# Optimization experiments

Measured on AMD Instinct MI355X. Metric: run time of the kernel, lower is better.

## Reference

```python
import math
import jax, jax.numpy as jnp
from jax import lax
import numpy as np

D_MODEL = 1024
BATCH = 16
SEQ = 256
DEPTH = 2
DEC_BATCH = 4
DEC_SEQ = 2048
PAST_LEN = 512

GRID_W = 64
GROUP_W = D_MODEL // 4
HEAD_DIM = 64
MLA_HEADS = GROUP_W // HEAD_DIM
MLA_NOPE = 64
MLA_ROPE = 32
MLA_VDIM = HEAD_DIM
MLA_KV_RANK = 128
MLA_QK = MLA_NOPE + MLA_ROPE
SWA_HEADS = GROUP_W // HEAD_DIM
SWA_KV_HEADS = 2
SWA_HD = HEAD_DIM
SWA_WINDOW = 128
SWA_BLOCK = 128
GDN_HEADS = GROUP_W // HEAD_DIM
GDN_DK = HEAD_DIM
GDN_DV = HEAD_DIM
GDN_CONV = 3
GDN_CHUNK = 64
HY_WIDTH = GROUP_W
HY_ORDER = 2
HY_CONV = 3
HY_BANDS = 8
HY_EMB = 1 + 2 * HY_BANDS
HY_FF = 64
D_FF = 4 * D_MODEL
Q_BLOCK = 128
ROPE_BASE = 10000.0
EPS = 1e-6
F32 = jnp.float32
IN_SIZES = (MLA_HEADS * MLA_QK, MLA_KV_RANK, MLA_ROPE,
            SWA_HEADS * SWA_HD, SWA_KV_HEADS * SWA_HD, SWA_KV_HEADS * SWA_HD,
            GDN_HEADS * (2 * GDN_DK + GDN_DV), GDN_HEADS * GDN_DV, 2 * GDN_HEADS, 2 * GDN_HEADS,
            (HY_ORDER + 1) * HY_WIDTH)
IN_COLS = sum(IN_SIZES)
SPLIT_POINTS = tuple(int(s) for s in np.cumsum(IN_SIZES)[:-1])


def rms_norm(x, g):
    xf = x.astype(F32)
    y = xf * lax.rsqrt(jnp.mean(xf * xf, axis=-1, keepdims=True) + EPS)
    return (y * g.astype(F32)).astype(x.dtype)


def l2norm(x):
    xf = x.astype(F32)
    return xf * lax.rsqrt(jnp.sum(xf * xf, axis=-1, keepdims=True) + EPS)


def axial_rope_angles(row, col, dim):
    n_freq = dim // 4
    inv = ROPE_BASE ** (-jnp.arange(n_freq, dtype=F32) / n_freq)
    ang = jnp.concatenate([row.astype(F32)[:, None] * inv, col.astype(F32)[:, None] * inv], axis=-1)
    return jnp.cos(ang), jnp.sin(ang)


def apply_rope(x, cs):
    cos, sin = cs
    xf = x.astype(F32)
    x1, x2 = xf[..., 0::2], xf[..., 1::2]
    c = cos[None, :, None, :]
    s = sin[None, :, None, :]
    return jnp.stack([x1 * c - x2 * s, x1 * s + x2 * c], axis=-1).reshape(x.shape).astype(x.dtype)


def softmax_with_sink(s, sink):
    m = jnp.maximum(jnp.max(s, axis=-1, keepdims=True), sink)
    p = jnp.exp(s - m)
    return p / (jnp.sum(p, axis=-1, keepdims=True) + jnp.exp(sink - m))


def dense_attention(q, k, v, scale, sink):
    B, Lq, H, dq = q.shape
    Hkv = k.shape[2]
    G = H // Hkv
    nb = Lq // Q_BLOCK
    qb = jnp.moveaxis(q.reshape(B, nb, Q_BLOCK, Hkv, G, dq), 1, 0)

    def one_block(qi):
        s = jnp.einsum('bqhgd,bshd->bhgqs', qi, k, preferred_element_type=F32) * scale
        if sink is None:
            p = jax.nn.softmax(s, axis=-1)
        else:
            p = softmax_with_sink(s, sink.astype(F32).reshape(1, Hkv, G, 1, 1))
        return jnp.einsum('bhgqs,bshd->bqhgd', p.astype(v.dtype), v)

    o = lax.map(one_block, qb)
    return jnp.moveaxis(o, 0, 1).reshape(B, Lq, H, v.shape[-1])


def banded_attention(q, k, v, k_ctx, v_ctx, sink):
    B, L, H, d = q.shape
    Hkv = k.shape[2]
    G = H // Hkv
    W = SWA_BLOCK
    nb = L // W
    pad = ((0, 0), (W, W), (0, 0), (0, 0))
    kp = jnp.pad(k, pad)
    vp = jnp.pad(v, pad)
    idx = jnp.arange(nb)[:, None] * W + jnp.arange(3 * W)[None, :]
    kb = kp[:, idx]
    vb = vp[:, idx]
    qb = q.reshape(B, nb, W, Hkv, G, d)
    scale = d ** -0.5
    s_loc = jnp.einsum('bnqhgd,bnshd->bnhgqs', qb, kb, preferred_element_type=F32) * scale
    qpos = jnp.arange(L).reshape(nb, W)
    kpos = idx - W
    valid = (kpos[:, None, :] >= 0) & (kpos[:, None, :] < L) & (jnp.abs(qpos[:, :, None] - kpos[:, None, :]) <= SWA_WINDOW)
    s_loc = jnp.where(valid[None, :, None, None], s_loc, -jnp.inf)
    s_ctx = jnp.einsum('bnqhgd,bshd->bnhgqs', qb, k_ctx, preferred_element_type=F32) * scale
    s = jnp.concatenate([s_loc, s_ctx], axis=-1)
    p = softmax_with_sink(s, sink.astype(F32).reshape(1, 1, Hkv, G, 1, 1)).astype(v.dtype)
    o = (jnp.einsum('bnhgqs,bnshd->bnqhgd', p[..., :3 * W], vb)
         + jnp.einsum('bnhgqs,bshd->bnqhgd', p[..., 3 * W:], v_ctx))
    return o.reshape(B, L, H, d)


def short_conv(x, w):
    K, C = w.shape
    return lax.conv_general_dilated(x, w.astype(x.dtype)[:, None, :], window_strides=(1,),
                                    padding=[(K // 2, K // 2)],
                                    dimension_numbers=('NWC', 'WIO', 'NWC'),
                                    feature_group_count=C)


def gated_delta_chunked(q, k, v, g_log, beta, s0):
    B, L, H, dk = k.shape
    dv = v.shape[-1]
    C = GDN_CHUNK
    n = L // C
    f = lambda t: t.astype(F32).reshape(B, n, C, H, -1).transpose(1, 0, 3, 2, 4)
    q_, k_, v_ = f(q), f(k), f(v)
    g_ = g_log.astype(F32).reshape(B, n, C, H).transpose(1, 0, 3, 2)
    b_ = beta.astype(F32).reshape(B, n, C, H).transpose(1, 0, 3, 2)
    decay = jnp.cumsum(g_, axis=-1)
    tri = jnp.tril(jnp.ones((C, C), dtype=bool))
    tri_strict = jnp.tril(jnp.ones((C, C), dtype=bool), -1)
    diff = decay[..., :, None] - decay[..., None, :]
    gam = jnp.where(tri, jnp.exp(jnp.where(tri, diff, 0.0)), 0.0)
    kb = k_ * b_[..., None]
    a = jnp.where(tri_strict, jnp.einsum('nbhcd,nbhsd->nbhcs', kb, k_) * gam, 0.0)
    rhs = jnp.concatenate([v_ * b_[..., None], kb * jnp.exp(decay)[..., None]], axis=-1)
    sol = lax.linalg.triangular_solve(a + jnp.eye(C, dtype=F32), rhs, left_side=True, lower=True,
                                      unit_diagonal=True)
    u_v, w = sol[..., :dv], sol[..., dv:]
    attn_qk = jnp.einsum('nbhcd,nbhsd->nbhcs', q_, k_) * gam
    q_dec = q_ * jnp.exp(decay)[..., None]
    k_tail = k_ * jnp.exp(decay[..., -1:] - decay)[..., None]
    tail = jnp.exp(decay[..., -1])

    def step(S, xs):
        uv_c, w_c, aqk_c, qd_c, kt_c, tl_c = xs
        u = uv_c - jnp.einsum('bhck,bhkv->bhcv', w_c, S)
        o = jnp.einsum('bhck,bhkv->bhcv', qd_c, S) + jnp.einsum('bhcs,bhsv->bhcv', aqk_c, u)
        S = S * tl_c[..., None, None] + jnp.einsum('bhck,bhcv->bhkv', kt_c, u)
        return S, o

    s_final, o = lax.scan(step, s0.astype(F32), (u_v, w, attn_qk, q_dec, k_tail, tail))
    return o.transpose(1, 0, 3, 2, 4).reshape(B, L, H, dv), s_final


def gdn_mixer(gqkv, gz, ga, gb, P, s0_f, s0_b):
    B, L, _ = gqkv.shape
    qkv = jax.nn.silu(short_conv(gqkv, P['gdn_conv']))
    q, k, v = jnp.split(qkv, 3, axis=-1)
    q = l2norm(q.reshape(B, L, GDN_HEADS, GDN_DK)) * (GDN_DK ** -0.5)
    k = l2norm(k.reshape(B, L, GDN_HEADS, GDN_DK))
    v = v.reshape(B, L, GDN_HEADS, GDN_DV)
    a = ga.reshape(B, L, 2, GDN_HEADS).astype(F32)
    b = gb.reshape(B, L, 2, GDN_HEADS).astype(F32)
    g_log = -jnp.exp(P['gdn_a_log'].astype(F32)) * jax.nn.softplus(a + P['gdn_dt_bias'].astype(F32))
    beta = jax.nn.sigmoid(b)
    o_f, s_f = gated_delta_chunked(q, k, v, g_log[:, :, 0], beta[:, :, 0], s0_f)
    flip = lambda t: jnp.flip(t, axis=1)
    o_b, s_b = gated_delta_chunked(flip(q), flip(k), flip(v), flip(g_log[:, :, 1]), flip(beta[:, :, 1]), s0_b)
    o = o_f + flip(o_b)
    o = rms_norm(o, P['gdn_norm']) * jax.nn.silu(gz.reshape(B, L, GDN_HEADS, GDN_DV).astype(F32))
    return o.reshape(B, L, GDN_HEADS * GDN_DV), s_f, s_b


def hyena_filters(L, P):
    t = jnp.arange(L, dtype=F32)
    t01 = t / max(L - 1, 1)
    w = 2.0 * math.pi * t / L
    bands = jnp.linspace(1e-4, HY_BANDS - 1, HY_BANDS, dtype=F32)
    feats = jnp.concatenate([t01[:, None], jnp.cos(w[:, None] * bands), -jnp.sin(w[:, None] * bands)], axis=-1)
    freq = P['hy_freq'].astype(F32)
    h = jnp.sin(freq[0] * (feats @ P['hy_w1'].astype(F32) + P['hy_b1'].astype(F32)))
    h = jnp.sin(freq[1] * (h @ P['hy_w2'].astype(F32) + P['hy_b2'].astype(F32)))
    h = h @ P['hy_w3'].astype(F32)
    dist = jnp.abs(t - (L // 2)) / (L / 2)
    h = h * jnp.exp(-dist[:, None] * jnp.abs(P['hy_decay'].astype(F32)))
    return jnp.transpose(h.reshape(L, HY_ORDER, HY_WIDTH), (1, 0, 2))


def long_conv_centred(u, h, bias):
    L = u.shape[1]
    uf = jnp.fft.rfft(u.astype(F32), n=2 * L, axis=1)
    hf = jnp.fft.rfft(h, n=2 * L, axis=0)
    y = jnp.fft.irfft(uf * hf[None], n=2 * L, axis=1)[:, L // 2: L // 2 + L]
    return y + u.astype(F32) * bias.astype(F32)


def hyena_mixer(hu, P):
    L = hu.shape[1]
    u = short_conv(hu, P['hy_conv'])
    v, x1, x2 = jnp.split(u.astype(F32), 3, axis=-1)
    filt = hyena_filters(L, P)
    z = x1 * long_conv_centred(v, filt[0], P['hy_bias'][0])
    return x2 * long_conv_centred(z, filt[1], P['hy_bias'][1])


def project(h, w_in):
    return jnp.split(jnp.einsum('bld,de->ble', h, w_in), SPLIT_POINTS, axis=-1)


def mla_expand(ckv, kpe, w_ukv):
    B, L, _ = ckv.shape
    kv = jnp.einsum('blr,re->ble', ckv, w_ukv).reshape(B, L, MLA_HEADS, MLA_NOPE + MLA_VDIM)
    k = jnp.concatenate([kv[..., :MLA_NOPE], jnp.broadcast_to(kpe[:, :, None, :], (B, L, MLA_HEADS, MLA_ROPE))], axis=-1)
    return k, kv[..., MLA_NOPE:]


def merge_heads(o_a, o_b, o_c, o_d, w_out, dtype):
    B, L = o_a.shape[:2]
# ... rest of the reference not shown
```

## Files before the change

### kernel.hip

```cpp
#include <hip/hip_runtime.h>
#include <hip/hip_cooperative_groups.h>
#include <cstdio>
#include <cstdint>
namespace cg = cooperative_groups;

typedef unsigned short bf16_t;
typedef short bf16x8 __attribute__((ext_vector_type(8)));
typedef float f32x4 __attribute__((ext_vector_type(4)));

#define NT 512
#define EPSV 1e-6f

constexpr int D = 1024, TC = 4096, TL = 8192, T = TC + TL, INC = 2864, INCP = 3072, DFF = 4096;
enum { I_XP = 0, I_XS, I_CCKV, I_CKPE, I_CSK, I_CSV, I_STATE, I_C, I_CCTX, I_WADA, I_BADA, I_GPREMIX, I_GPOSTMIX, I_GPREMLP, I_GPOSTMLP,
       I_WIN, I_WOUT, I_KVNORM, I_WUKV, I_SINK, I_GCONV, I_GALOG, I_GDT, I_GNORM, I_HCONV, I_HW1, I_HB1, I_HW2, I_HB2, I_HW3, I_HFREQ,
       I_HDECAY, I_HBIAS, I_W1, I_W2, N_IN };
constexpr int C_MQ = 0, C_CKV = 384, C_KPE = 512, C_SQ = 544, C_SK = 800, C_SV = 928, C_GQKV = 1056, C_GZ = 1824, C_GA = 2080, C_GB = 2088, C_HU = 2096;
constexpr size_t O_YP = 0, O_YS = (size_t)TC * D, O_CKV = (size_t)T * D, O_KPE = O_CKV + 16 * 2 * 256 * 128, O_SK = O_KPE + 16 * 2 * 256 * 32,
                 O_SV = O_SK + 16 * 2 * 256 * 128, O_ST = O_SV + 16 * 2 * 256 * 128;

constexpr size_t al(size_t x) { return (x + 255) & ~(size_t)255; }
constexpr size_t W_WIN = 0;
constexpr size_t W_WOUT = W_WIN + al((size_t)2 * INCP * D * 2);
constexpr size_t W_W1 = W_WOUT + al((size_t)2 * D * D * 2);
// ... 42 lines not shown
constexpr size_t W_OVL_END = W_GW + al((size_t)1536 * 4096 * 2);
static_assert(W_OVL_END <= W_CKVN, "overlay overflow");
constexpr size_t W_OP = W_PROJ;
static_assert(W_OP + (size_t)T * D * 4 <= W_CKVN, "OP overflow");
constexpr size_t W_HID = W_BIG;
constexpr size_t W_M = W_HID + al((size_t)T * DFF * 2);
constexpr size_t W_END = (W_M + (size_t)T * D * 4) > W_MIX_END ? (W_M + (size_t)T * D * 4) : W_MIX_END;
static_assert(W_END <= (size_t)256 * 1024 * 1024, "workspace overflow");

struct KP {
    const float* in[N_IN];
    float* out;
    unsigned char* ws;
    int ph_lo, ph_hi;
    int tid, pad;
    int zoff, pad2;
};

__device__ __forceinline__ const float* pin(const KP& p, int i) {
    const char* kp = (const char*)__builtin_amdgcn_kernarg_segment_ptr();
    return *(const float* const*)(kp + i * 8 + p.zoff);
}
__device__ __forceinline__ float bf2f(bf16_t v) { return __uint_as_float(((unsigned)v) << 16); }
__device__ __forceinline__ bf16_t f2bf(float f) {
    unsigned u = __float_as_uint(f);
    u += 0x7fffu + ((u >> 16) & 1u);
    return (bf16_t)(u >> 16);
}
__device__ __forceinline__ float wave_sum(float v) {
#pragma unroll
    for (int o = 32; o > 0; o >>= 1) v += __shfl_xor(v, o);
// ... 726 lines not shown
}


__device__ __forceinline__ float xmax16(float v) { auto r = __builtin_amdgcn_permlane16_swap(__float_as_uint(v), __float_as_uint(v), false, false); return fmaxf(__uint_as_float(r[0]), __uint_as_float(r[1])); }
__device__ __forceinline__ float xmax32(float v) { auto r = __builtin_amdgcn_permlane32_swap(__float_as_uint(v), __float_as_uint(v), false, false); return fmaxf(__uint_as_float(r[0]), __uint_as_float(r[1])); }
__device__ __forceinline__ float xsum16(float v) { auto r = __builtin_amdgcn_permlane16_swap(__float_as_uint(v), __float_as_uint(v), false, false); return __uint_as_float(r[0]) + __uint_as_float(r[1]); }
__device__ __forceinline__ float xsum32(float v) { auto r = __builtin_amdgcn_permlane32_swap(__float_as_uint(v), __float_as_uint(v), false, false); return __uint_as_float(r[0]) + __uint_as_float(r[1]); }
typedef short s16x4 __attribute__((ext_vector_type(4)));
#define LDS_AS __attribute__((address_space(3)))
template <int TYPE  >
__device__ __forceinline__ void attn_unit(const KP& p, int l, bool lat, int b, int h, int qb, unsigned char* lds) {
    constexpr int NKS = TYPE == 0 ? 3 : 2;
    constexpr int KSTR = TYPE == 0 ? 208 : 144;
    constexpr int VSTR = 160;
    constexpr int KT = 128, MT = KT / 16;
    constexpr int KBUF = KT * KSTR, VBUF = KT * VSTR;
    const int tid = p.tid, wid = tid >> 6, lane = tid & 63, fr = lane & 15, g = lane >> 4;
    const int L = lat ? 2048 : 256, seq0 = lat ? TC + b * 2048 : b * 256;
    const int q0 = qb * 128;
    const int tql = q0 + wid * 16 + fr;
    const int hk = h >> 1;
    bf16x8 qf[NKS];
    {
        const bf16_t* qp = TYPE == 0 ? wsp<bf16_t>(p, W_QMLA) + (size_t)(seq0 + tql) * 384 + h * 96 : wsp<bf16_t>(p, W_QSWA) + (size_t)(seq0 + tql) * 256 + h * 64;
#pragma unroll
        for (int ks = 0; ks < NKS; ks++) qf[ks] = *(const bf16x8*)(qp + ks * 32 + g * 8);
    }
    const float sc2 = (TYPE == 0 ? 0.10206207261596577f : 0.125f) * 1.4426950408889634f;
    float m2 = TYPE == 0 ? -1e30f : pin(p, I_SINK)[l * 4 + h] * 1.4426950408889634f;
    float lsum = (TYPE == 1 && g == 0) ? 1.f : 0.f;
    f32x4 oacc[4];
#pragma unroll
    for (int i = 0; i < 4; i++) oacc[i] = (f32x4){0.f, 0.f, 0.f, 0.f};
    int j0 = 0, j1 = L;
    if (TYPE == 1 && lat) { j0 = q0 - 128; if (j0 < 0) j0 = 0; j1 = q0 + 256; if (j1 > L) j1 = L; }
    const int nt0 = (j1 - j0) / KT, nt = nt0 + (lat ? 512 / KT : 0);
    uint4 ra0, ra1, ra2, ra3, ra4, rb0, rb1, rb2, rb3, rb4;
    auto tile_ptrs = [&](int it, const bf16_t*& kb, int& kstr, const bf16_t*& pb, const bf16_t*& vb, int& vstr) __attribute__((always_inline)) {
        if (it < nt0) {
            const size_t t0 = (size_t)seq0 + j0 + it * KT;
            if (TYPE == 0) { kb = wsp<bf16_t>(p, W_KVX) + t0 * 512 + h * 128; kstr = 512; pb = wsp<bf16_t>(p, W_KPE) + t0 * 32; vb = kb + 64; vstr = 512; }
            else { kb = wsp<bf16_t>(p, W_KSWA) + t0 * 128 + hk * 64; kstr = 128; pb = nullptr; vb = wsp<bf16_t>(p, W_VSWA) + t0 * 128 + hk * 64; vstr = 128; }
        } else {
            const size_t t0 = (size_t)l * 2048 + b * 512 + (it - nt0) * KT;
            if (TYPE == 0) { kb = wsp<bf16_t>(p, W_KVC) + t0 * 512 + h * 128; kstr = 512; pb = wsp<bf16_t>(p, W_KPEC) + t0 * 32; vb = kb + 64; vstr = 512; }
            else { kb = wsp<bf16_t>(p, W_KSWC) + t0 * 128 + hk * 64; kstr = 128; pb = nullptr; vb = wsp<bf16_t>(p, W_VSWC) + t0 * 128 + hk * 64; vstr = 128; }
        }
    };
#define ATT_GLOAD(R0, R1, R2, R3, R4, it_) do { const bf16_t* kb_; const bf16_t* pb_; const bf16_t* vb_; int ks_, vs_; tile_ptrs((it_), kb_, ks_, pb_, vb_, vs_); \
        R0 = *(const uint4*)(kb_ + (size_t)(tid >> 3) * ks_ + (tid & 7) * 8); R1 = *(const uint4*)(kb_ + (size_t)(64 + (tid >> 3)) * ks_ + (tid & 7) * 8); \
        R2 = *(const uint4*)(vb_ + (size_t)(tid >> 3) * vs_ + (tid & 7) * 8); R3 = *(const uint4*)(vb_ + (size_t)(64 + (tid >> 3)) * vs_ + (tid & 7) * 8); \
        if (TYPE == 0) R4 = *(const uint4*)(pb_ + (size_t)(tid >> 2) * 32 + (tid & 3) * 8); } while (0)
#define ATT_LSTORE(R0, R1, R2, R3, R4, buf_) do { unsigned char* kd_ = lds + (buf_) * (KBUF + VBUF); unsigned char* vd_ = kd_ + KBUF; \
        *(uint4*)(kd_ + (tid >> 3) * KSTR + (tid & 7) * 16) = R0; *(uint4*)(kd_ + (64 + (tid >> 3)) * KSTR + (tid & 7) * 16) = R1; \
        *(uint4*)(vd_ + (tid >> 3) * VSTR + (tid & 7) * 16) = R2; *(uint4*)(vd_ + (64 + (tid >> 3)) * VSTR + (tid & 7) * 16) = R3; \
        if (TYPE == 0) *(uint4*)(kd_ + (tid >> 2) * KSTR + 128 + (tid & 3) * 16) = R4; } while (0)
    auto compute_tile = [&](int it) __attribute__((always_inline)) {
        const unsigned char* kd = lds + (it & 1) * (KBUF + VBUF);
        const unsigned char* vd = kd + KBUF;
        f32x4 sacc[MT];
#pragma unroll
        for (int mt = 0; mt < MT; mt++) sacc[mt] = (f32x4){0.f, 0.f, 0.f, 0.f};
#pragma unroll
        for (int ks = 0; ks < NKS; ks++)
#pragma unroll
            for (int mt = 0; mt < MT; mt++) {
                bf16x8 a = *(const bf16x8*)(kd + (mt * 16 + fr) * KSTR + ks * 64 + g * 16);
                sacc[mt] = __builtin_amdgcn_mfma_f32_16x16x32_bf16(a, qf[ks], sacc[mt], 0, 0, 0);
            }
        float mx = -3e38f;
        const bool domask = (TYPE == 1) && lat && (it < nt0);
        const int jbase = j0 + it * KT + 4 * g;
#pragma unroll
        for (int mt = 0; mt < MT; mt++)
#pragma unroll
            for (int r = 0; r < 4; r++) {
                float s = sacc[mt][r] * sc2;
                if (domask) { int dlt = tql - (jbase + mt * 16 + r); if (dlt > 128 || dlt < -128) s = -1e30f; }
                sacc[mt][r] = s;
                mx = fmaxf(mx, s);
            }
        mx = xmax16(mx);
        mx = xmax32(mx);
        const float mn = fmaxf(m2, mx);
        const float alpha = __builtin_amdgcn_exp2f(m2 - mn);
        m2 = mn;
        float ps = 0.f;
#pragma unroll
        for (int mt = 0; mt < MT; mt++)
#pragma unroll
            for (int r = 0; r < 4; r++) { float pv = __builtin_amdgcn_exp2f(sacc[mt][r] - mn); sacc[mt][r] = pv; ps += pv; }
        lsum = lsum * alpha + ps;
#pragma unroll
        for (int i = 0; i < 4; i++) oacc[i] *= alpha;
        bf16x8 pf[MT / 2];
#pragma unroll
        for (int s = 0; s < MT / 2; s++) {
            union { unsigned u[4]; bf16x8 v; } cv;
            cv.u[0] = pg8::cvt_pk_bf16(sacc[2 * s][0], sacc[2 * s][1]); cv.u[1] = pg8::cvt_pk_bf16(sacc[2 * s][2], sacc[2 * s][3]);
            cv.u[2] = pg8::cvt_pk_bf16(sacc[2 * s + 1][0], sacc[2 * s + 1][1]); cv.u[3] = pg8::cvt_pk_bf16(sacc[2 * s + 1][2], sacc[2 * s + 1][3]);
            pf[s] = cv.v;
        }
#pragma unroll
        for (int md = 0; md < 4; md++)
#pragma unroll
            for (int s = 0; s < MT / 2; s++) {
                const unsigned char* va = vd + (32 * s + 4 * g + (fr >> 2)) * VSTR + (md * 16 + (fr & 3) * 4) * 2;
                s16x4 lo = __builtin_amdgcn_ds_read_tr16_b64_v4i16((LDS_AS s16x4*)(va));
                s16x4 hi = __builtin_amdgcn_ds_read_tr16_b64_v4i16((LDS_AS s16x4*)(va + 16 * VSTR));
                bf16x8 a;
                a[0] = lo[0]; a[1] = lo[1]; a[2] = lo[2]; a[3] = lo[3]; a[4] = hi[0]; a[5] = hi[1]; a[6] = hi[2]; a[7] = hi[3];
                oacc[md] = __builtin_amdgcn_mfma_f32_16x16x32_bf16(a, pf[s], oacc[md], 0, 0, 0);
            }
    };
    __syncthreads();
    ATT_GLOAD(ra0, ra1, ra2, ra3, ra4, 0);
    ATT_LSTORE(ra0, ra1, ra2, ra3, ra4, 0);
    if (nt > 1) ATT_GLOAD(rb0, rb1, rb2, rb3, rb4, 1);
    __syncthreads();
#pragma unroll 1
    for (int it = 0; it < nt; it += 2) {
        if (it + 2 < nt) ATT_GLOAD(ra0, ra1, ra2, ra3, ra4, it + 2);
        compute_tile(it);
        if (it + 1 < nt) ATT_LSTORE(rb0, rb1, rb2, rb3, rb4, 1);
        __syncthreads();
        if (it + 1 < nt) {
            if (it + 3 < nt) ATT_GLOAD(rb0, rb1, rb2, rb3, rb4, it + 3);
            compute_tile(it + 1);
            if (it + 2 < nt) ATT_LSTORE(ra0, ra1, ra2, ra3, ra4, 0);
            __syncthreads();
        }
    }
    lsum = xsum16(lsum);
    lsum = xsum32(lsum);
    const float inv = 1.f / lsum;
    bf16_t* O = wsp<bf16_t>(p, W_H) + (size_t)(seq0 + tql) * 1024 + (TYPE == 0 ? 0 : 256) + h * 64;
#pragma unroll
    for (int md = 0; md < 4; md++) {
        uint2 w;
        w.x = (unsigned)f2bf(oacc[md][0] * inv) | ((unsigned)f2bf(oacc[md][1] * inv) << 16);
        w.y = (unsigned)f2bf(oacc[md][2] * inv) | ((unsigned)f2bf(oacc[md][3] * inv) << 16);
        *(uint2*)(O + md * 16 + 4 * g) = w;
    }
}

struct GdnCombo { bool lat; int b, dir, h, L, seq0, nch, ubase; };
__device__ __forceinline__ GdnCombo gdn_combo(int cid  ) {
    GdnCombo c;
    c.lat = cid >= 128;
    const int x = c.lat ? cid - 128 : cid;
    c.b = x >> 3; c.dir = (x >> 2) & 1; c.h = x & 3;
    c.L = c.lat ? 2048 : 256; c.seq0 = c.lat ? TC + c.b * 2048 : c.b * 256; c.nch = c.lat ? 32 : 4;
    c.ubase = c.lat ? 512 + x * 32 : x * 4;
    return c;
}
constexpr int G1_SLOT = 64 * 68 * 4 + 512 + 4096;
__device__ __forceinline__ void gdn_g1_unit(const KP& p, int l, int bu  , unsigned char* lds) {
// ... 25 lines not shown
        for (int x = 0; x < 4; x++) {
            const size_t tk = tok_of(16 * x + fr);
#pragma unroll
            for (int ks = 0; ks < 2; ks++) {
                kf[x][ks] = *(const bf16x8*)(GK + tk * 256 + cb.h * 64 + ks * 32 + g * 8);
                if (half == 1) qf[x][ks] = *(const bf16x8*)(GQ + tk * 256 + cb.h * 64 + ks * 32 + g * 8);
                else qf[x][ks] = kf[x][ks];
            }
        }
#pragma unroll
        for (int nt = 0; nt < 4; nt++) {
            const int c = 16 * nt + fr;
            const float dc = decs[c], bc = betas[c];
#pragma unroll
            for (int mt = 0; mt < 4; mt++) {
                f32x4 acc = (f32x4){0.f, 0.f, 0.f, 0.f};
#pragma unroll
                for (int ks = 0; ks < 2; ks++) acc = __builtin_amdgcn_mfma_f32_16x16x32_bf16(kf[mt][ks], qf[nt][ks], acc, 0, 0, 0);
                const int s0 = 16 * mt + 4 * g;
                f32x4 ds = *(const f32x4*)(decs + s0);
                f32x4 o;
#pragma unroll
                for (int r = 0; r < 4; r++) {
                    const int s = s0 + r;
                    const float gm = __expf(dc - ds[r]);
                    if (half == 0) o[r] = (s < c) ? bc * acc[r] * gm : 0.f;
                    else o[r] = (s <= c) ? acc[r] * gm : 0.f;
                }
                if (half == 0) *(f32x4*)(As + c * 68 + s0) = o;
                else {
                    uint2 w;
// ... 34 lines not shown
                for (int nt = 0; nt < 4; nt++) X[i][nt][r] = bf2f(srcp[16 * nt]) * sc;
            }
#pragma unroll
            for (int j = 0; j < 4; j++) {
                if (j < i) {
#pragma unroll
                    for (int ks = 0; ks < 4; ks++) {
                        const float av = -As[(16 * i + fr) * 68 + 16 * j + 4 * g + ks];
#pragma unroll
                        for (int nt = 0; nt < 4; nt++) X[i][nt] = __builtin_amdgcn_mfma_f32_16x16x4f32(av, X[j][nt][ks], X[i][nt], 0, 0, 0);
                    }
                }
            }
            f32x4 Y[4];
#pragma unroll
            for (int nt = 0; nt < 4; nt++) Y[nt] = (f32x4){0.f, 0.f, 0.f, 0.f};
#pragma unroll
            for (int ks = 0; ks < 4; ks++) {
                const float tv = Tl[(i * 16 + fr) * 16 + 4 * g + ks];
#pragma unroll
                for (int nt = 0; nt < 4; nt++) Y[nt] = __builtin_amdgcn_mfma_f32_16x16x4f32(tv, X[i][nt][ks], Y[nt], 0, 0, 0);
            }
#pragma unroll
            for (int nt = 0; nt < 4; nt++) X[i][nt] = Y[nt];
        }
        if (half == 0) {
            bf16_t* dst = wsp<bf16_t>(p, W_GUV) + (size_t)nu * 4096 + lane * 4;
#pragma unroll
            for (int i = 0; i < 4; i++)
#pragma unroll
                for (int nt = 0; nt < 4; nt++) {
// ... 39 lines not shown
__device__ __forceinline__ void gdn_g2_unit(const KP& p, int l, int bu  , unsigned char* lds) {
    const int tid = p.tid, wid = __builtin_amdgcn_readfirstlane(tid >> 6), lane = tid & 63, fr = lane & 15, g = lane >> 4;
    const int cid = (bu < 32) ? 128 + bu : bu - 32;
    const int nb = wid & 3, mh = wid >> 2;
    const GdnCombo cb = gdn_combo(cid);
    const bf16_t* GQ = wsp<bf16_t>(p, W_GQ);
    f32x4 S[4];
    if (cb.lat) {
        const float* st = pin(p, I_STATE) + ((((size_t)cb.b * 2 + l) * 2 + cb.dir) * 4 + cb.h) * 4096;
#pragma unroll
        for (int mt = 0; mt < 4; mt++)
#pragma unroll
            for (int r = 0; r < 4; r++) S[mt][r] = st[(16 * mt + 4 * g + r) * 64 + 16 * nb + fr];
    } else {
#pragma unroll
        for (int mt = 0; mt < 4; mt++) S[mt] = (f32x4){0.f, 0.f, 0.f, 0.f};
    }
    bf16_t* OUT = wsp<bf16_t>(p, cb.dir ? W_OB : W_OF);
    const int lrow = tid >> 3, lpart = tid & 7;
    uint4 rw, rq, ra, rk, ru, re; float rtail;
#define G2_GLOAD(n_) do { const size_t nu_ = (size_t)cb.ubase + (n_); \
        rw = *(const uint4*)(wsp<bf16_t>(p, W_GW) + nu_ * 4096 + lrow * 64 + lpart * 8); \
        ra = *(const uint4*)(wsp<bf16_t>(p, W_GAQK) + nu_ * 4096 + lrow * 64 + lpart * 8); \
        rk = *(const uint4*)(wsp<bf16_t>(p, W_GKTT) + nu_ * 4096 + lrow * 64 + lpart * 8); \
        ru = *(const uint4*)(wsp<bf16_t>(p, W_GUV) + nu_ * 4096 + tid * 8); \
        { const int pos_ = (n_) * 64 + lrow; const size_t tk_ = (size_t)cb.seq0 + (cb.dir ? cb.L - 1 - pos_ : pos_); \
          rq = *(const uint4*)(GQ + tk_ * 256 + cb.h * 64 + lpart * 8); } \
        re = *(const uint4*)(wsp<float>(p, W_GEDEC) + nu_ * 64 + (tid & 15) * 4); \
        rtail = wsp<float>(p, W_GTAIL)[nu_]; } while (0)
#define G2_LSTORE(buf_) do { unsigned char* b_ = lds + (buf_) * G2_BUF; \
        *(uint4*)(b_ + lrow * G2_ROW + lpart * 16) = rw; *(uint4*)(b_ + G2_MAT + lrow * G2_ROW + lpart * 16) = rq; \
// ... 11 lines not shown
        bf16x8 sb[2];
#pragma unroll
        for (int s = 0; s < 2; s++) {
            union { unsigned u[4]; bf16x8 v; } cv;
            cv.u[0] = pg8::cvt_pk_bf16(S[2 * s][0], S[2 * s][1]); cv.u[1] = pg8::cvt_pk_bf16(S[2 * s][2], S[2 * s][3]);
            cv.u[2] = pg8::cvt_pk_bf16(S[2 * s + 1][0], S[2 * s + 1][1]); cv.u[3] = pg8::cvt_pk_bf16(S[2 * s + 1][2], S[2 * s + 1][3]);
            sb[s] = cv.v;
        }
        f32x4 uacc[2], oq[2], oa[2];
#pragma unroll
        for (int i = 0; i < 2; i++) {
            const int mt = 2 * mh + i;
            const uint2 uvw = *(const uint2*)(bb + G2_UV + ((nb * 4 + mt) * 64 + lane) * 8);
            uacc[i][0] = __uint_as_float(uvw.x << 16); uacc[i][1] = __uint_as_float(uvw.x & 0xffff0000u);
            uacc[i][2] = __uint_as_float(uvw.y << 16); uacc[i][3] = __uint_as_float(uvw.y & 0xffff0000u);
            oq[i] = (f32x4){0.f, 0.f, 0.f, 0.f};
            oa[i] = (f32x4){0.f, 0.f, 0.f, 0.f};
#pragma unroll
            for (int s = 0; s < 2; s++) {
                const bf16x8 wf = *(const bf16x8*)(bb + (16 * mt + fr) * G2_ROW + s * 64 + g * 16);
                const unsigned char* qrow = bb + G2_MAT + (16 * mt + fr) * G2_ROW + s * 64 + g * 8;
                const uint2 qlo = *(const uint2*)(qrow), qhi = *(const uint2*)(qrow + 32);
                union { uint4 u; bf16x8 v; } qf; qf.u = make_uint4(qlo.x, qlo.y, qhi.x, qhi.y);
                uacc[i] = __builtin_amdgcn_mfma_f32_16x16x32_bf16(wf, sb[s], uacc[i], 0, 0, 0);
                oq[i] = __builtin_amdgcn_mfma_f32_16x16x32_bf16(qf.v, sb[s], oq[i], 0, 0, 0);
            }
        }
        union { uint4 u; bf16x8 v; } uown, uoth;
        uown.u = make_uint4(pg8::cvt_pk_bf16(uacc[0][0], uacc[0][1]), pg8::cvt_pk_bf16(uacc[0][2], uacc[0][3]), pg8::cvt_pk_bf16(uacc[1][0], uacc[1][1]), pg8::cvt_pk_bf16(uacc[1][2], uacc[1][3]));
        *(uint4*)(lds + G2_X + ((nb * 2 + mh) * 64 + lane) * 16) = uown.u;
        __syncthreads();
        uoth.u = *(const uint4*)(lds + G2_X + ((nb * 2 + (1 - mh)) * 64 + lane) * 16);
// ... 103 lines not shown
        const int bt = i / (L / 8), s8 = i % (L / 8);
        *(uint4*)(ubuf + bt * UBL + 256 + s8 * 8) = *(const uint4*)(HVt + sbase + bt * L + s8 * 8);
    }
    __syncthreads();
    const int i0blk = LAT ? 16 * wid : 0;
    int dlo = -(NB / 2); if (i0blk - NB > dlo) dlo = i0blk - NB;
    int dhi = NB / 2; if (i0blk + 15 < dhi) dhi = i0blk + 15;
    const int P = 1 - (fr & 1);
    const float bias0 = pin(p, I_HBIAS)[(l * 2 + 0) * 256 + c], bias1 = pin(p, I_HBIAS)[(l * 2 + 1) * 256 + c];
#pragma unroll 1
    for (int order = 0; order < 2; order++) {
        const bf16_t* hrp = hr + (order * 2 + P) * HRLEN;
        const bf16_t* ub = order == 0 ? ubuf : zbuf;
        f32x4 acc[NTW];
#pragma unroll
        for (int nt = 0; nt < NTW; nt++) acc[nt] = (f32x4){0.f, 0.f, 0.f, 0.f};
#pragma unroll 1
        for (int d = dlo; d <= dhi; d += 2) {
            const int x0 = XOFF - 16 * d - 16 * (g >> 1) + 8 * (g & 1) - fr;
            const unsigned* ap = (const unsigned*)(hrp + (x0 - P));
            union { unsigned u[4]; bf16x8 v; } af;
            af.u[0] = ap[0]; af.u[1] = ap[1]; af.u[2] = ap[2]; af.u[3] = ap[3];
            const int uoff = 16 * (i0blk + fr - d - (g >> 1)) + 8 * (g & 1) + 256;
#pragma unroll
            for (int nt = 0; nt < NTW; nt++) {
                const int bt = LAT ? nt : 2 * wid + nt;
                const bf16x8 bf = *(const bf16x8*)(ub + bt * UBL + uoff);
                acc[nt] = __builtin_amdgcn_mfma_f32_16x16x32_bf16(af.v, bf, acc[nt], 0, 0, 0);
            }
        }
        const int t4 = 16 * (i0blk + fr) + 4 * g;
// ... 37 lines not shown
        const int idx = tid + i * 512, tk = idx >> 5, cp = idx & 31;
        *(uint4*)(O + (size_t)(tok0 + tk) * 1024 + 768 + cp * 8) = *(const uint4*)(tl + tk * 264 + cp * 8);
    }
}

constexpr size_t W_CTR = W_BAR + 14336;
__device__ __forceinline__ int queue_next(const KP& p, int ph, int nvb, unsigned char* lds) {
    volatile __attribute__((address_space(3))) unsigned* w = (volatile __attribute__((address_space(3))) unsigned*)(lds + 131072 + 8);
    __syncthreads();
    if (p.tid == 0) *w = (unsigned)nvb + __hip_atomic_fetch_add((unsigned*)(p.ws + W_CTR) + ph + 32 * p.pad, 1u, __ATOMIC_RELAXED, __HIP_MEMORY_SCOPE_AGENT);
    __syncthreads();
    return (int)*w;
}

__device__ __forceinline__ void mix_a_phase(const KP& p, int l, int vb, int nvb, unsigned char* lds) {
    for (int u = vb; u < 32 + 256 + 256 + 256 + 128 + 128 + 128 + 256; u = queue_next(p, 1 + 11 * l + 4, nvb, lds)) {
        int v = u, type, b = 0, x1 = 0, x2 = 0; bool lat = true;
        if (v < 32) { type = 0; x1 = v; }
        else if ((v -= 32) < 256) { type = 1; lat = true; b = v >> 6; x1 = (v >> 4) & 3; x2 = v & 15; }
        else if ((v -= 256) < 256) { type = 3; x1 = v; }
        else if ((v -= 256) < 256) { type = 2; lat = true; b = v >> 6; x1 = (v >> 4) & 3; x2 = v & 15; }
        else if ((v -= 256) < 128) { type = 0; x1 = 32 + v; }
        else if ((v -= 128) < 128) { type = 1; lat = false; b = v >> 3; x1 = (v >> 1) & 3; x2 = v & 1; }
        else if ((v -= 128) < 128) { type = 2; lat = false; b = v >> 3; x1 = (v >> 1) & 3; x2 = v & 1; }
        else { v -= 128; type = 4; x1 = v; }
        KP q = p;
        asm volatile("" : "+v"(q.tid));
        if (type == 0) gdn_g2_unit(q, l, x1, lds);
        else if (type == 1) attn_unit<0>(q, l, lat, b, x1, x2, lds);
        else if (type == 2) attn_unit<1>(q, l, lat, b, x1, x2, lds);
        else if (type == 3) hyena_mfma_unit<2048, 4>(q, l, x1, lds);
        else hyena_mfma_unit<256, 16>(q, l, x1, lds);
    }
}

__device__ __forceinline__ void mix_b_phase(const KP& p, int l, int vb, int nvb, unsigned char* lds) {
    const int wid = p.tid >> 6, lane = p.tid & 63;
    for (int u = vb; u < 192 + 1536; u += nvb) {
        if (u < 192) { yt_transpose_unit(p, u, lds); continue; }
        const size_t tok = (size_t)(u - 192) * 8 + wid;
        const bf16_t* OF = wsp<bf16_t>(p, W_OF); const bf16_t* OB = wsp<bf16_t>(p, W_OB);
        const bf16_t* GZ = wsp<bf16_t>(p, W_GZ);
        bf16_t* O = wsp<bf16_t>(p, W_H);
#pragma unroll
        for (int h = 0; h < 4; h++) {
            float o = bf2f(OF[tok * 256 + h * 64 + lane]) + bf2f(OB[tok * 256 + h * 64 + lane]);
            float ss = wave_sum(o * o);
            float r = rsqrtf(ss * (1.f / 64.f) + EPSV);
// ... 185 lines not shown
    __shared__ __attribute__((aligned(16))) unsigned char lds[131072 + 16];
    cg::grid_group grid = cg::this_grid();
    volatile LAS3 unsigned* st = (volatile LAS3 unsigned*)(lds + 131072);
    if (threadIdx.x == 0) { st[0] = 0u; st[1] = 0u; st[2] = 0u; st[3] = 0u; }
    __syncthreads();
    XcdBarrier xb = xcd_barrier_post((unsigned*)(p.ws + W_BAR), st);
#ifdef PROBE_REPEAT
    int rep = 0;
    for (int ph = p.ph_lo; ph < p.ph_hi; ph++) {
        KP q = p;
        q.tid = threadIdx.x;
        q.pad = rep;
        asm volatile("" : "+v"(q.tid));
        asm volatile("" : "+s"(q.ws), "+s"(q.out));
        q.zoff = 0; asm volatile("" : "+s"(q.zoff));
        int vbq = blockIdx.x, nvbq = gridDim.x; asm volatile("" : "+s"(vbq), "+s"(nvbq));
        run_phase(q, ph, vbq, nvbq, lds);
        if (ph + 1 < p.ph_hi) xcd_barrier(xb);
        if (PROBE_REPEAT(ph) && !rep) { rep = 1; ph--; } else rep = 0;
    }
#else
#pragma unroll
    for (int ph = 0; ph < NPH; ph++) {
        KP q = p;
        q.tid = threadIdx.x;
        asm volatile("" : "+v"(q.tid));
        asm volatile("" : "+s"(q.ws), "+s"(q.out));
        q.zoff = 0; asm volatile("" : "+s"(q.zoff));
        int vbq = blockIdx.x, nvbq = gridDim.x; asm volatile("" : "+s"(vbq), "+s"(nvbq));
        run_phase(q, ph, vbq, nvbq, lds);
        if (ph + 1 < NPH) {
            int hh = q.ph_hi; asm volatile("" : "+s"(hh));
            if (hh > 4096) grid.sync();
            else xcd_barrier(xb);
        }
    }
#endif
}

extern "C" void kernel_launch(void* const* d_in, const int* in_sizes, int n_in, void* d_out, int out_size, void* d_ws, size_t ws_size, hipStream_t stream) {
    static int grid_blocks = 0;
    if (!grid_blocks) {
        int dev = 0, cus = 0, per_cu = 0;
// ... 18 lines not shown
```

Measured before the change: 1.494 ms.

## Process two query sub-tiles per wave in attention and split mixer work queues

Each attention work unit now covers 256 queries instead of 128, with every wave holding two 16-row query fragments. Each K/V tile loaded into LDS is therefore reused across twice as many queries, and per-tile work is split into 64-key halves to limit register use. The single mixed work queue for phase A is replaced by per-kernel-type queues, and accumulator zero-initialisation goes through an opaque register value, likely to control how the compiler materialises zeros. The risks are higher register pressure and half as many attention units, which gives less load balancing.

```diff
diff --git a/kernel.hip b/kernel.hip
--- a/kernel.hip
+++ b/kernel.hip
@@ -80,7 +80,7 @@
     unsigned char* ws;
     int ph_lo, ph_hi;
     int tid, pad;
-    int zoff, pad2;
+    int zoff; float zf;
 };
 
 __device__ __forceinline__ const float* pin(const KP& p, int i) {
@@ -837,26 +837,32 @@
     constexpr int KSTR = TYPE == 0 ? 208 : 144;
     constexpr int VSTR = 160;
     constexpr int KT = 128, MT = KT / 16;
+    constexpr int NQ = 2;
     constexpr int KBUF = KT * KSTR, VBUF = KT * VSTR;
     const int tid = p.tid, wid = tid >> 6, lane = tid & 63, fr = lane & 15, g = lane >> 4;
     const int L = lat ? 2048 : 256, seq0 = lat ? TC + b * 2048 : b * 256;
-    const int q0 = qb * 128;
-    const int tql = q0 + wid * 16 + fr;
+    const int q0 = qb * 256;
+    const int tq0 = q0 + wid * 32 + fr;
     const int hk = h >> 1;
-    bf16x8 qf[NKS];
-    {
-        const bf16_t* qp = TYPE == 0 ? wsp<bf16_t>(p, W_QMLA) + (size_t)(seq0 + tql) * 384 + h * 96 : wsp<bf16_t>(p, W_QSWA) + (size_t)(seq0 + tql) * 256 + h * 64;
-#pragma unroll
-        for (int ks = 0; ks < NKS; ks++) qf[ks] = *(const bf16x8*)(qp + ks * 32 + g * 8);
+    bf16x8 qf[NQ][NKS];
+#pragma unroll
+    for (int q = 0; q < NQ; q++) {
+        const bf16_t* qp = TYPE == 0 ? wsp<bf16_t>(p, W_QMLA) + (size_t)(seq0 + tq0 + 16 * q) * 384 + h * 96 : wsp<bf16_t>(p, W_QSWA) + (size_t)(seq0 + tq0 + 16 * q) * 256 + h * 64;
+#pragma unroll
+        for (int ks = 0; ks < NKS; ks++) qf[q][ks] = *(const bf16x8*)(qp + ks * 32 + g * 8);
     }
     const float sc2 = (TYPE == 0 ? 0.10206207261596577f : 0.125f) * 1.4426950408889634f;
-    float m2 = TYPE == 0 ? -1e30f : pin(p, I_SINK)[l * 4 + h] * 1.4426950408889634f;
-    float lsum = (TYPE == 1 && g == 0) ? 1.f : 0.f;
-    f32x4 oacc[4];
-#pragma unroll
-    for (int i = 0; i < 4; i++) oacc[i] = (f32x4){0.f, 0.f, 0.f, 0.f};
+    float m2[NQ], lsum[NQ];
+    f32x4 oacc[NQ][4];
+#pragma unroll
+    for (int q = 0; q < NQ; q++) {
+        m2[q] = TYPE == 0 ? -1e30f : pin(p, I_SINK)[l * 4 + h] * 1.4426950408889634f;
+        lsum[q] = (TYPE == 1 && g == 0) ? 1.f : 0.f;
+#pragma unroll
+        for (int i = 0; i < 4; i++) oacc[q][i] = (f32x4){p.zf, p.zf, p.zf, p.zf};
+    }
     int j0 = 0, j1 = L;
-    if (TYPE == 1 && lat) { j0 = q0 - 128; if (j0 < 0) j0 = 0; j1 = q0 + 256; if (j1 > L) j1 = L; }
+    if (TYPE == 1 && lat) { j0 = q0 - 128; if (j0 < 0) j0 = 0; j1 = q0 + 384; if (j1 > L) j1 = L; }
     const int nt0 = (j1 - j0) / KT, nt = nt0 + (lat ? 512 / KT : 0);
     uint4 ra0, ra1, ra2, ra3, ra4, rb0, rb1, rb2, rb3, rb4;
     auto tile_ptrs = [&](int it, const bf16_t*& kb, int& kstr, const bf16_t*& pb, const bf16_t*& vb, int& vstr) __attribute__((always_inline)) {
@@ -881,60 +887,70 @@
     auto compute_tile = [&](int it) __attribute__((always_inline)) {
         const unsigned char* kd = lds + (it & 1) * (KBUF + VBUF);
         const unsigned char* vd = kd + KBUF;
-        f32x4 sacc[MT];
-#pragma unroll
-        for (int mt = 0; mt < MT; mt++) sacc[mt] = (f32x4){0.f, 0.f, 0.f, 0.f};
-#pragma unroll
-        for (int ks = 0; ks < NKS; ks++)
-#pragma unroll
-            for (int mt = 0; mt < MT; mt++) {
-                bf16x8 a = *(const bf16x8*)(kd + (mt * 16 + fr) * KSTR + ks * 64 + g * 16);
-                sacc[mt] = __builtin_amdgcn_mfma_f32_16x16x32_bf16(a, qf[ks], sacc[mt], 0, 0, 0);
-            }
-        float mx = -3e38f;
         const bool domask = (TYPE == 1) && lat && (it < nt0);
-        const int jbase = j0 + it * KT + 4 * g;
-#pragma unroll
-        for (int mt = 0; mt < MT; mt++)
-#pragma unroll
-            for (int r = 0; r < 4; r++) {
-                float s = sacc[mt][r] * sc2;
-                if (domask) { int dlt = tql - (jbase + mt * 16 + r); if (dlt > 128 || dlt < -128) s = -1e30f; }
-                sacc[mt][r] = s;
-                mx = fmaxf(mx, s);
-            }
-        mx = xmax16(mx);
-        mx = xmax32(mx);
-        const float mn = fmaxf(m2, mx);
-        const float alpha = __builtin_amdgcn_exp2f(m2 - mn);
-        m2 = mn;
-        float ps = 0.f;
-#pragma unroll
-        for (int mt = 0; mt < MT; mt++)
-#pragma unroll
-            for (int r = 0; r < 4; r++) { float pv = __builtin_amdgcn_exp2f(sacc[mt][r] - mn); sacc[mt][r] = pv; ps += pv; }
-        lsum = lsum * alpha + ps;
-#pragma unroll
-        for (int i = 0; i < 4; i++) oacc[i] *= alpha;
-        bf16x8 pf[MT / 2];
-#pragma unroll
-        for (int s = 0; s < MT / 2; s++) {
-            union { unsigned u[4]; bf16x8 v; } cv;
-            cv.u[0] = pg8::cvt_pk_bf16(sacc[2 * s][0], sacc[2 * s][1]); cv.u[1] = pg8::cvt_pk_bf16(sacc[2 * s][2], sacc[2 * s][3]);
-            cv.u[2] = pg8::cvt_pk_bf16(sacc[2 * s + 1][0], sacc[2 * s + 1][1]); cv.u[3] = pg8::cvt_pk_bf16(sacc[2 * s + 1][2], sacc[2 * s + 1][3]);
-            pf[s] = cv.v;
-        }
-#pragma unroll
-        for (int md = 0; md < 4; md++)
-#pragma unroll
-            for (int s = 0; s < MT / 2; s++) {
-                const unsigned char* va = vd + (32 * s + 4 * g + (fr >> 2)) * VSTR + (md * 16 + (fr & 3) * 4) * 2;
-                s16x4 lo = __builtin_amdgcn_ds_read_tr16_b64_v4i16((LDS_AS s16x4*)(va));
-                s16x4 hi = __builtin_amdgcn_ds_read_tr16_b64_v4i16((LDS_AS s16x4*)(va + 16 * VSTR));
-                bf16x8 a;
-                a[0] = lo[0]; a[1] = lo[1]; a[2] = lo[2]; a[3] = lo[3]; a[4] = hi[0]; a[5] = hi[1]; a[6] = hi[2]; a[7] = hi[3];
-                oacc[md] = __builtin_amdgcn_mfma_f32_16x16x32_bf16(a, pf[s], oacc[md], 0, 0, 0);
-            }
+#pragma unroll
+        for (int hf = 0; hf < 2; hf++) {
+            f32x4 sacc[NQ][4];
+#pragma unroll
+            for (int q = 0; q < NQ; q++)
+#pragma unroll
+                for (int mt = 0; mt < 4; mt++) sacc[q][mt] = (f32x4){p.zf, p.zf, p.zf, p.zf};
+#pragma unroll
+            for (int ks = 0; ks < NKS; ks++)
+#pragma unroll
+                for (int mt = 0; mt < 4; mt++) {
+                    bf16x8 a = *(const bf16x8*)(kd + (hf * 64 + mt * 16 + fr) * KSTR + ks * 64 + g * 16);
+#pragma unroll
+                    for (int q = 0; q < NQ; q++) sacc[q][mt] = __builtin_amdgcn_mfma_f32_16x16x32_bf16(a, qf[q][ks], sacc[q][mt], 0, 0, 0);
+                }
+            const int jbase = j0 + it * KT + hf * 64 + 4 * g;
+            bf16x8 pf[NQ][2];
+#pragma unroll
+            for (int q = 0; q < NQ; q++) {
+                float mx = -3e38f;
+#pragma unroll
+                for (int mt = 0; mt < 4; mt++)
+#pragma unroll
+                    for (int r = 0; r < 4; r++) {
+                        float s = sacc[q][mt][r] * sc2;
+                        if (domask) { int dlt = tq0 + 16 * q - (jbase + mt * 16 + r); if (dlt > 128 || dlt < -128) s = -1e30f; }
+                        sacc[q][mt][r] = s;
+                        mx = fmaxf(mx, s);
+                    }
+                mx = xmax16(mx);
+                mx = xmax32(mx);
+                const float mn = fmaxf(m2[q], mx);
+                const float alpha = __builtin_amdgcn_exp2f(m2[q] - mn);
+                m2[q] = mn;
+                float ps = 0.f;
+#pragma unroll
+                for (int mt = 0; mt < 4; mt++)
+#pragma unroll
+                    for (int r = 0; r < 4; r++) { float pv = __builtin_amdgcn_exp2f(sacc[q][mt][r] - mn); sacc[q][mt][r] = pv; ps += pv; }
+                lsum[q] = lsum[q] * alpha + ps;
+#pragma unroll
+                for (int i = 0; i < 4; i++) oacc[q][i] *= alpha;
+#pragma unroll
+                for (int s = 0; s < 2; s++) {
+                    union { unsigned u[4]; bf16x8 v; } cv;
+                    cv.u[0] = pg8::cvt_pk_bf16(sacc[q][2 * s][0], sacc[q][2 * s][1]); cv.u[1] = pg8::cvt_pk_bf16(sacc[q][2 * s][2], sacc[q][2 * s][3]);
+                    cv.u[2] = pg8::cvt_pk_bf16(sacc[q][2 * s + 1][0], sacc[q][2 * s + 1][1]); cv.u[3] = pg8::cvt_pk_bf16(sacc[q][2 * s + 1][2], sacc[q][2 * s + 1][3]);
+                    pf[q][s] = cv.v;
+                }
+            }
+#pragma unroll
+            for (int md = 0; md < 4; md++)
+#pragma unroll
+                for (int s = 0; s < 2; s++) {
+                    const unsigned char* va = vd + (hf * 64 + 32 * s + 4 * g + (fr >> 2)) * VSTR + (md * 16 + (fr & 3) * 4) * 2;
+                    s16x4 lo = __builtin_amdgcn_ds_read_tr16_b64_v4i16((LDS_AS s16x4*)(va));
+                    s16x4 hi = __builtin_amdgcn_ds_read_tr16_b64_v4i16((LDS_AS s16x4*)(va + 16 * VSTR));
+                    bf16x8 a;
+                    a[0] = lo[0]; a[1] = lo[1]; a[2] = lo[2]; a[3] = lo[3]; a[4] = hi[0]; a[5] = hi[1]; a[6] = hi[2]; a[7] = hi[3];
+#pragma unroll
+                    for (int q = 0; q < NQ; q++) oacc[q][md] = __builtin_amdgcn_mfma_f32_16x16x32_bf16(a, pf[q][s], oacc[q][md], 0, 0, 0);
+                }
+        }
     };
     __syncthreads();
     ATT_GLOAD(ra0, ra1, ra2, ra3, ra4, 0);
@@ -954,16 +970,19 @@
             __syncthreads();
         }
     }
-    lsum = xsum16(lsum);
-    lsum = xsum32(lsum);
-    const float inv = 1.f / lsum;
-    bf16_t* O = wsp<bf16_t>(p, W_H) + (size_t)(seq0 + tql) * 1024 + (TYPE == 0 ? 0 : 256) + h * 64;
-#pragma unroll
-    for (int md = 0; md < 4; md++) {
-        uint2 w;
-        w.x = (unsigned)f2bf(oacc[md][0] * inv) | ((unsigned)f2bf(oacc[md][1] * inv) << 16);
-        w.y = (unsigned)f2bf(oacc[md][2] * inv) | ((unsigned)f2bf(oacc[md][3] * inv) << 16);
-        *(uint2*)(O + md * 16 + 4 * g) = w;
+#pragma unroll
+    for (int q = 0; q < NQ; q++) {
+        float ls = xsum16(lsum[q]);
+        ls = xsum32(ls);
+        const float inv = 1.f / ls;
+        bf16_t* O = wsp<bf16_t>(p, W_H) + (size_t)(seq0 + tq0 + 16 * q) * 1024 + (TYPE == 0 ? 0 : 256) + h * 64;
+#pragma unroll
+        for (int md = 0; md < 4; md++) {
+            uint2 w;
+            w.x = pg8::cvt_pk_bf16(oacc[q][md][0] * inv, oacc[q][md][1] * inv);
+            w.y = pg8::cvt_pk_bf16(oacc[q][md][2] * inv, oacc[q][md][3] * inv);
+            *(uint2*)(O + md * 16 + 4 * g) = w;
+        }
     }
 }
 
@@ -1019,7 +1038,7 @@
             const float dc = decs[c], bc = betas[c];
 #pragma unroll
             for (int mt = 0; mt < 4; mt++) {
-                f32x4 acc = (f32x4){0.f, 0.f, 0.f, 0.f};
+                f32x4 acc = (f32x4){p.zf, p.zf, p.zf, p.zf};
 #pragma unroll
                 for (int ks = 0; ks < 2; ks++) acc = __builtin_amdgcn_mfma_f32_16x16x32_bf16(kf[mt][ks], qf[nt][ks], acc, 0, 0, 0);
                 const int s0 = 16 * mt + 4 * g;
@@ -1084,7 +1103,7 @@
             }
             f32x4 Y[4];
 #pragma unroll
-            for (int nt = 0; nt < 4; nt++) Y[nt] = (f32x4){0.f, 0.f, 0.f, 0.f};
+            for (int nt = 0; nt < 4; nt++) Y[nt] = (f32x4){p.zf, p.zf, p.zf, p.zf};
 #pragma unroll
             for (int ks = 0; ks < 4; ks++) {
                 const float tv = Tl[(i * 16 + fr) * 16 + 4 * g + ks];
@@ -1154,7 +1173,7 @@
             for (int r = 0; r < 4; r++) S[mt][r] = st[(16 * mt + 4 * g + r) * 64 + 16 * nb + fr];
     } else {
 #pragma unroll
-        for (int mt = 0; mt < 4; mt++) S[mt] = (f32x4){0.f, 0.f, 0.f, 0.f};
+        for (int mt = 0; mt < 4; mt++) S[mt] = (f32x4){p.zf, p.zf, p.zf, p.zf};
     }
     bf16_t* OUT = wsp<bf16_t>(p, cb.dir ? W_OB : W_OF);
     const int lrow = tid >> 3, lpart = tid & 7;
@@ -1196,8 +1215,8 @@
             const uint2 uvw = *(const uint2*)(bb + G2_UV + ((nb * 4 + mt) * 64 + lane) * 8);
             uacc[i][0] = __uint_as_float(uvw.x << 16); uacc[i][1] = __uint_as_float(uvw.x & 0xffff0000u);
             uacc[i][2] = __uint_as_float(uvw.y << 16); uacc[i][3] = __uint_as_float(uvw.y & 0xffff0000u);
-            oq[i] = (f32x4){0.f, 0.f, 0.f, 0.f};
-            oa[i] = (f32x4){0.f, 0.f, 0.f, 0.f};
+            oq[i] = (f32x4){p.zf, p.zf, p.zf, p.zf};
+            oa[i] = (f32x4){p.zf, p.zf, p.zf, p.zf};
 #pragma unroll
             for (int s = 0; s < 2; s++) {
                 const bf16x8 wf = *(const bf16x8*)(bb + (16 * mt + fr) * G2_ROW + s * 64 + g * 16);
@@ -1331,7 +1350,7 @@
         const bf16_t* ub = order == 0 ? ubuf : zbuf;
         f32x4 acc[NTW];
 #pragma unroll
-        for (int nt = 0; nt < NTW; nt++) acc[nt] = (f32x4){0.f, 0.f, 0.f, 0.f};
+        for (int nt = 0; nt < NTW; nt++) acc[nt] = (f32x4){p.zf, p.zf, p.zf, p.zf};
 #pragma unroll 1
         for (int d = dlo; d <= dhi; d += 2) {
             const int x0 = XOFF - 16 * d - 16 * (g >> 1) + 8 * (g & 1) - fr;
@@ -1399,24 +1418,16 @@
 }
 
 __device__ __forceinline__ void mix_a_phase(const KP& p, int l, int vb, int nvb, unsigned char* lds) {
-    for (int u = vb; u < 32 + 256 + 256 + 256 + 128 + 128 + 128 + 256; u = queue_next(p, 1 + 11 * l + 4, nvb, lds)) {
-        int v = u, type, b = 0, x1 = 0, x2 = 0; bool lat = true;
-        if (v < 32) { type = 0; x1 = v; }
-        else if ((v -= 32) < 256) { type = 1; lat = true; b = v >> 6; x1 = (v >> 4) & 3; x2 = v & 15; }
-        else if ((v -= 256) < 256) { type = 3; x1 = v; }
-        else if ((v -= 256) < 256) { type = 2; lat = true; b = v >> 6; x1 = (v >> 4) & 3; x2 = v & 15; }
-        else if ((v -= 256) < 128) { type = 0; x1 = 32 + v; }
-        else if ((v -= 128) < 128) { type = 1; lat = false; b = v >> 3; x1 = (v >> 1) & 3; x2 = v & 1; }
-        else if ((v -= 128) < 128) { type = 2; lat = false; b = v >> 3; x1 = (v >> 1) & 3; x2 = v & 1; }
-        else { v -= 128; type = 4; x1 = v; }
-        KP q = p;
-        asm volatile("" : "+v"(q.tid));
-        if (type == 0) gdn_g2_unit(q, l, x1, lds);
-        else if (type == 1) attn_unit<0>(q, l, lat, b, x1, x2, lds);
-        else if (type == 2) attn_unit<1>(q, l, lat, b, x1, x2, lds);
-        else if (type == 3) hyena_mfma_unit<2048, 4>(q, l, x1, lds);
-        else hyena_mfma_unit<256, 16>(q, l, x1, lds);
-    }
+    const int qb = 8 * l;
+    for (int u = vb; u < 160; u = queue_next(p, qb + 0, nvb, lds)) { KP q = p; asm volatile("" : "+v"(q.tid)); gdn_g2_unit(q, l, u, lds); }
+    for (int u = queue_next(p, qb + 1, 0, lds); u < 192; u = queue_next(p, qb + 1, 0, lds)) { KP q = p; asm volatile("" : "+v"(q.tid));
+        const bool lt = u < 128; const int v = lt ? u : u - 128;
+        attn_unit<0>(q, l, lt, lt ? v >> 5 : v >> 2, lt ? (v >> 3) & 3 : v & 3, lt ? v & 7 : 0, lds); }
+    for (int u = queue_next(p, qb + 2, 0, lds); u < 192; u = queue_next(p, qb + 2, 0, lds)) { KP q = p; asm volatile("" : "+v"(q.tid));
+        const bool lt = u < 128; const int v = lt ? u : u - 128;
+        attn_unit<1>(q, l, lt, lt ? v >> 5 : v >> 2, lt ? (v >> 3) & 3 : v & 3, lt ? v & 7 : 0, lds); }
+    for (int u = queue_next(p, qb + 3, 0, lds); u < 256; u = queue_next(p, qb + 3, 0, lds)) { KP q = p; asm volatile("" : "+v"(q.tid)); hyena_mfma_unit<2048, 4>(q, l, u, lds); }
+    for (int u = queue_next(p, qb + 4, 0, lds); u < 256; u = queue_next(p, qb + 4, 0, lds)) { KP q = p; asm volatile("" : "+v"(q.tid)); hyena_mfma_unit<256, 16>(q, l, u, lds); }
 }
 
 __device__ __forceinline__ void mix_b_phase(const KP& p, int l, int vb, int nvb, unsigned char* lds) {
@@ -1632,6 +1643,7 @@
         asm volatile("" : "+v"(q.tid));
         asm volatile("" : "+s"(q.ws), "+s"(q.out));
         q.zoff = 0; asm volatile("" : "+s"(q.zoff));
+        q.zf = 0.f; asm volatile("" : "+v"(q.zf));
         int vbq = blockIdx.x, nvbq = gridDim.x; asm volatile("" : "+s"(vbq), "+s"(nvbq));
         run_phase(q, ph, vbq, nvbq, lds);
         if (ph + 1 < p.ph_hi) xcd_barrier(xb);
@@ -1645,6 +1657,7 @@
         asm volatile("" : "+v"(q.tid));
         asm volatile("" : "+s"(q.ws), "+s"(q.out));
         q.zoff = 0; asm volatile("" : "+s"(q.zoff));
+        q.zf = 0.f; asm volatile("" : "+v"(q.zf));
         int vbq = blockIdx.x, nvbq = gridDim.x; asm volatile("" : "+s"(vbq), "+s"(nvbq));
         run_phase(q, ph, vbq, nvbq, lds);
         if (ph + 1 < NPH) {
```

New measurement: 1.461 ms. 2.2% less time.
